# Kernel optimization log

Hardware: AMD Instinct MI355X
Metric: run time of the kernel (lower is better)

Reference implementation:

```python
"""Hybrid decoder trunk with parallel head groups (Hymba-style) mixing a causal
Conformer convolution module and stick-breaking attention.

Inputs:
  x : (BATCH, SEQ, D_MODEL) float32 residual stream
  p : (DEPTH, BATCH, SEQ, PLE_DIM) float32 per-layer input embeddings
  plus stacked per-layer parameters (leading axis DEPTH) and a final norm gain.
Output:
  (BATCH, SEQ, D_MODEL) float32

Per layer i:
  hn = RMSNorm(h)
  u  = hn @ W_in[i]  -> columns split into
       attention group: q, k, v, gate   (ATTN_DIM each, N_HEADS x HEAD_DIM)
       conv group     : glu_value, glu_gate, gate (CONV_DIM each)
  attention: stick-breaking, strictly causal, no positional encoding,
       swept in 128-query blocks; per-head RMSNorm; * silu(gate)
  conv: GLU -> causal depthwise conv (width 31) -> LayerNorm over channels ->
       swish -> pointwise projection; RMSNorm; * silu(gate)
  h = h + concat(attn, conv) @ W_out[i]
  h = h + (p[i] @ W_ple[i]) * sigmoid(RMSNorm(h) @ W_ple_gate[i])
Final RMSNorm.
"""
import jax, jax.numpy as jnp
from jax import lax
import numpy as np

D_MODEL = 1024
BATCH = 8
SEQ = 2048
DEPTH = 2

D_MIX = D_MODEL
ATTN_DIM = D_MIX // 2
CONV_DIM = D_MIX - ATTN_DIM
HEAD_DIM = 64
N_HEADS = ATTN_DIM // HEAD_DIM
CONV_WIDTH = 31
Q_BLOCK = 128
PLE_DIM = 256
D_IN = 4 * ATTN_DIM + 3 * CONV_DIM
EPS = 1e-6


def rms_norm(x, g):
    xf = x.astype(jnp.float32)
    y = xf * lax.rsqrt(jnp.mean(xf * xf, axis=-1, keepdims=True) + EPS)
    return (y * g.astype(jnp.float32)).astype(x.dtype)


def layer_norm(x, g, b):
    xf = x.astype(jnp.float32)
    mu = jnp.mean(xf, axis=-1, keepdims=True)
    xc = xf - mu
    y = xc * lax.rsqrt(jnp.mean(xc * xc, axis=-1, keepdims=True) + EPS)
    return (y * g.astype(jnp.float32) + b.astype(jnp.float32)).astype(x.dtype)


def stick_breaking_attention(q, k, v):
    """q, k, v: (B, S, H, Dh). Strictly causal stick-breaking attention.
    A[t,s] = sigmoid(z_ts) * prod_{s<j<t} (1 - sigmoid(z_tj)), s < t, computed in
    log space with a reverse cumulative sum of log(1 - beta) terms."""
    S = q.shape[1]
    scale = HEAD_DIM ** -0.5
    outs = []
    for blk in range(S // Q_BLOCK):
        q0 = blk * Q_BLOCK
        kend = q0 + Q_BLOCK
        qb = q[:, q0:kend]
        kb = k[:, :kend]
        vb = v[:, :kend]
        z = jnp.einsum('bqhd,bkhd->bhqk', qb, kb).astype(jnp.float32) * scale
        qpos = q0 + jnp.arange(Q_BLOCK)[:, None]
        kpos = jnp.arange(kend)[None, :]
        causal = kpos < qpos
        log_1m_beta = jnp.where(causal, -jax.nn.softplus(z), 0.0)
        suffix = lax.cumsum(log_1m_beta, axis=3, reverse=True) - log_1m_beta
        log_a = jax.nn.log_sigmoid(z) + suffix
        a = jnp.where(causal, jnp.exp(log_a), 0.0)
        outs.append(jnp.einsum('bhqk,bkhd->bqhd', a.astype(v.dtype), vb))
    return jnp.concatenate(outs, axis=1)


def causal_depthwise_conv(x, w, b):
    """x: (B, S, C); w: (CONV_WIDTH, C); b: (C,). Left-padded so out[t] uses x[<=t]."""
    rhs = w[:, None, :].astype(x.dtype)
    y = lax.conv_general_dilated(
        x, rhs, window_strides=(1,), padding=((CONV_WIDTH - 1, 0),),
        dimension_numbers=('NWC', 'WIO', 'NWC'), feature_group_count=x.shape[-1])
    return y + b.astype(x.dtype)


def setup_inputs(seed: int = 0) -> dict:
    key = jax.random.key(seed)
    ks = jax.random.split(key, 16)
    f32 = jnp.float32
    nrm = lambda k, shape, s: jax.random.normal(k, shape, f32) * s
    return {
        "x": nrm(ks[0], (BATCH, SEQ, D_MODEL), 1.0),
        "p": nrm(ks[1], (DEPTH, BATCH, SEQ, PLE_DIM), 1.0),
        "norm_g": 1.0 + nrm(ks[2], (DEPTH, D_MODEL), 0.02),
        "w_in": nrm(ks[3], (DEPTH, D_MODEL, D_IN), D_MODEL ** -0.5),
        "attn_out_g": 1.0 + nrm(ks[4], (DEPTH, HEAD_DIM), 0.02),
        "dw_w": nrm(ks[5], (DEPTH, CONV_WIDTH, CONV_DIM), CONV_WIDTH ** -0.5),
        "dw_b": nrm(ks[6], (DEPTH, CONV_DIM), 0.02),
        "conv_ln_g": 1.0 + nrm(ks[7], (DEPTH, CONV_DIM), 0.02),
        "conv_ln_b": nrm(ks[8], (DEPTH, CONV_DIM), 0.02),
        "w_pw": nrm(ks[9], (DEPTH, CONV_DIM, CONV_DIM), CONV_DIM ** -0.5),
        "conv_out_g": 1.0 + nrm(ks[10], (DEPTH, CONV_DIM), 0.02),
        "w_out": nrm(ks[11], (DEPTH, D_MIX, D_MODEL), D_MIX ** -0.5),
        "ple_norm_g": 1.0 + nrm(ks[12], (DEPTH, D_MODEL), 0.02),
        "w_ple_gate": nrm(ks[13], (DEPTH, D_MODEL, D_MODEL), D_MODEL ** -0.5),
        "w_ple": nrm(ks[14], (DEPTH, PLE_DIM, D_MODEL), PLE_DIM ** -0.5),
        "final_g": 1.0 + nrm(ks[15], (D_MODEL,), 0.02),
    }


def reference(x, p, norm_g, w_in, attn_out_g, dw_w, dw_b, conv_ln_g, conv_ln_b,
              w_pw, conv_out_g, w_out, ple_norm_g, w_ple_gate, w_ple, final_g):
    B, S, _ = x.shape
    split_at = np.cumsum([ATTN_DIM, ATTN_DIM, ATTN_DIM, ATTN_DIM,
                          CONV_DIM, CONV_DIM])
    h = x
    for i in range(DEPTH):
        hn = rms_norm(h, norm_g[i])
        u = hn @ w_in[i]
        q, k, v, g_attn, c_val, c_gate, g_conv = jnp.split(u, split_at, axis=-1)

        heads = lambda t: t.reshape(B, S, N_HEADS, HEAD_DIM)
        o = stick_breaking_attention(heads(q), heads(k), heads(v))
        o = rms_norm(o, attn_out_g[i]).reshape(B, S, ATTN_DIM)
        y_attn = o * jax.nn.silu(g_attn)

        c = c_val * jax.nn.sigmoid(c_gate)
        c = causal_depthwise_conv(c, dw_w[i], dw_b[i])
        c = jax.nn.silu(layer_norm(c, conv_ln_g[i], conv_ln_b[i]))
        c = c @ w_pw[i]
        y_conv = rms_norm(c, conv_out_g[i]) * jax.nn.silu(g_conv)

        y = jnp.concatenate([y_attn, y_conv], axis=-1) @ w_out[i]
        h = h + y

        gate = jax.nn.sigmoid(rms_norm(h, ple_norm_g[i]) @ w_ple_gate[i])
        h = h + (p[i].astype(h.dtype) @ w_ple[i]) * gate
    return rms_norm(h, final_g)
```

## Files before the change

kernel.hip:

```cpp
#include <hip/hip_runtime.h>
#include <hip/hip_cooperative_groups.h>
#include <cstdio>
#include <cstdint>
namespace cg = cooperative_groups;
namespace pg8 {
#define PG8_LAS __attribute__((address_space(3)))
typedef unsigned short bf16_t;
typedef short bf16x8 __attribute__((ext_vector_type(8)));
typedef float f32x4 __attribute__((ext_vector_type(4)));
typedef unsigned u32x4 __attribute__((ext_vector_type(4)));
constexpr int BM = 256, BK = 64, HALF = 128, HTB = HALF * BK * 2  , STAGE_BYTES = 8 * HTB, NXCD = 8, WGM = 8;

__host__ __device__ __forceinline__ int lds_byte(int r, int c) { const int st = (r >> 4) * 2 + (c >> 5), rr = r & 15, cc = c & 31, ob = rr * 64 + cc * 2; return st * 1024 + (ob ^ (((ob >> 9) & 1) << 5)); }
__host__ __device__ __forceinline__ void stage_rc(int b, int& R, int& C) { const int st = b / 1024, sb = b % 1024, swz = sb ^ (((sb >> 9) & 1) << 5); R = (st >> 1) * 16 + swz / 64; C = (st & 1) * 32 + (swz % 64) / 2; }
__host__ __device__ __forceinline__ int perm32(int rho) { const int n = rho >> 4, i = rho & 15; return 8 * (i >> 2) + 4 * n + (i & 3); }

struct Unit { int pm, pn; };
struct Gemm { const bf16_t* A; const bf16_t* Bt; int M, N, K; };

struct StaticOrder {
    int nM, nN, nwg, G, c;
    __host__ __device__ void init(int M, int N, int G_, int c_) { nM = M / BM; nN = N / BM; nwg = nM * nN; G = G_; c = c_; }
    __host__ __device__ bool next(int i, Unit& u) const {
        const long L = (long)i * G + c; if (L >= nwg) return false;
// ... 272 lines not shown
            for (int m = 0; m < 4; ++m) {
                const int row = u.pm * 256 + ai * 128 + wr * 64 + m * 16 + fr;
#pragma unroll
                for (int bj = 0; bj < 2; ++bj) {
                    const int col0 = u.pn * 256 + bj * 128 + wc * 32 + 8 * fq;
                    const f32x4 v0 = acc[ai][bj][m][0], v1 = acc[ai][bj][m][1];
                    u32x4 w; w[0] = pk2(v0[0], v0[1]); w[1] = pk2(v0[2], v0[3]); w[2] = pk2(v1[0], v1[1]); w[3] = pk2(v1[2], v1[3]);
                    *(u32x4*)(EB + (size_t)row * DM + col0) = w;
                }
                asm volatile("" ::: "memory");
            }
    }
};

template <bool BB> struct EpiOut {
    static constexpr bool PERM = true, AFTER_DRAIN = false; static constexpr int MID_T = 8;
    const float* base; const bf16_t* baseb; bf16_t* HB; float* ss; const float* ssC;
    __device__ __forceinline__ void mid(f32x4 (&acc)[2][2][4][2], const pg8::Unit& u) const {
        int t_ = threadIdx.x; asm volatile("" : "+v"(t_));
        const int lane = t_ & 63, fr = lane & 15, fq = lane >> 4, wid_ = __builtin_amdgcn_readfirstlane(t_ >> 6), wr = wid_ >> 2;
        f32x2 pc[2][4];
#pragma unroll
        for (int ai = 0; ai < 2; ++ai)
#pragma unroll
            for (int m = 0; m < 4; ++m) pc[ai][m] = *(const f32x2*)(ssC + (size_t)(u.pm * 256 + ai * 128 + wr * 64 + m * 16 + fr) * 8 + fq * 2);
#pragma unroll
        for (int ai = 0; ai < 2; ++ai)
#pragma unroll
            for (int m = 0; m < 4; ++m) {
                const f32x2 p = pc[ai][m];
                float s = p[0] + p[1];
                s += shx(s, 16, lane); s += shx(s, 32, lane);
                const float rs = frsq(s * (1.0f / CD) + EPS);
#pragma unroll
                for (int bj = 0; bj < 2; ++bj)
#pragma unroll
                    for (int n = 0; n < 2; ++n) acc[ai][bj][m][n] = acc[ai][bj][m][n] * rs;
            }
    }
    __device__ __forceinline__ void operator()(const f32x4 (&acc)[2][2][4][2], const pg8::Unit& u, int, int, int, int) const {
        int t_ = threadIdx.x; asm volatile("" : "+v"(t_));
        const int lane = t_ & 63, fr = lane & 15, fq = lane >> 4, wid_ = __builtin_amdgcn_readfirstlane(t_ >> 6), wr = wid_ >> 2, wc = wid_ & 3;
#pragma unroll
        for (int ai = 0; ai < 2; ++ai)
#pragma unroll
            for (int mp = 0; mp < 2; ++mp) {
                f32x4 bs[2][2][2];
#pragma unroll
                for (int mm = 0; mm < 2; ++mm)
#pragma unroll
                    for (int bj = 0; bj < 2; ++bj) {
                        const size_t off = (size_t)(u.pm * 256 + ai * 128 + wr * 64 + (2 * mp + mm) * 16 + fr) * DM + u.pn * 256 + bj * 128 + wc * 32 + 8 * fq;
                        if constexpr (BB) { const u32x4 r1 = *(const u32x4*)(baseb + off); f32x4 t0 = {bflo(r1[0]), bfhi(r1[0]), bflo(r1[1]), bfhi(r1[1])}, t1 = {bflo(r1[2]), bfhi(r1[2]), bflo(r1[3]), bfhi(r1[3])}; bs[mm][bj][0] = t0; bs[mm][bj][1] = t1; }
                        else { bs[mm][bj][0] = *(const f32x4*)(base + off); bs[mm][bj][1] = *(const f32x4*)(base + off + 4); }
                    }
#pragma unroll
                for (int mm = 0; mm < 2; ++mm) {
                    const int m = 2 * mp + mm;
                    const int row = u.pm * 256 + ai * 128 + wr * 64 + m * 16 + fr;
                    float sq = 0.f;
#pragma unroll
                    for (int bj = 0; bj < 2; ++bj) {
                        const size_t off = (size_t)row * DM + u.pn * 256 + bj * 128 + wc * 32 + 8 * fq;
                        const f32x4 h0 = bs[mm][bj][0] + acc[ai][bj][m][0], h1 = bs[mm][bj][1] + acc[ai][bj][m][1];
                        u32x4 w; w[0] = pk2(h0[0], h0[1]); w[1] = pk2(h0[2], h0[3]); w[2] = pk2(h1[0], h1[1]); w[3] = pk2(h1[2], h1[3]);
                        *(u32x4*)(HB + off) = w;
                        sq += (h0[0] * h0[0] + h0[1] * h0[1]) + (h0[2] * h0[2] + h0[3] * h0[3]) + (h1[0] * h1[0] + h1[1] * h1[1]) + (h1[2] * h1[2] + h1[3] * h1[3]);
                    }
                    sq += shx(sq, 16, lane); sq += shx(sq, 32, lane);
                    if (fq == 0) ss[(size_t)row * 16 + u.pn * 4 + wc] = sq;
                }
                asm volatile("" ::: "memory");
            }
    }
};

template <bool WF> struct EpiGate {
    static constexpr bool PERM = true, AFTER_DRAIN = false; static constexpr int MID_T = 0;
    float* out; const bf16_t* H1; const bf16_t* EB; bf16_t* HB; const float* ss_in; float* ss_out; int dummy;
    __device__ __forceinline__ void operator()(const f32x4 (&acc)[2][2][4][2], const pg8::Unit& u, int, int, int, int) const {
        int t_ = threadIdx.x; asm volatile("" : "+v"(t_));
        const int lane = t_ & 63, fr = lane & 15, fq = lane >> 4, wid_ = __builtin_amdgcn_readfirstlane(t_ >> 6), wr = wid_ >> 2, wc = wid_ & 3;
        f32x4 pp[2][4];
#pragma unroll
        for (int ai = 0; ai < 2; ++ai)
#pragma unroll
            for (int m = 0; m < 4; ++m) pp[ai][m] = *(const f32x4*)(ss_in + (size_t)(u.pm * 256 + ai * 128 + wr * 64 + m * 16 + fr) * 16 + fq * 4);
        float rsv[2][4];
#pragma unroll
        for (int ai = 0; ai < 2; ++ai)
#pragma unroll
            for (int m = 0; m < 4; ++m) {
                float s_ = (pp[ai][m][0] + pp[ai][m][1]) + (pp[ai][m][2] + pp[ai][m][3]);
                s_ += shx(s_, 16, lane); s_ += shx(s_, 32, lane);
                rsv[ai][m] = frsq(s_ * (1.0f / DM) + EPS);
            }
        asm volatile("" ::: "memory");
#pragma unroll
        for (int ai = 0; ai < 2; ++ai)
#pragma unroll
            for (int mp = 0; mp < 2; ++mp) {
                u32x4 bs[2][2], es[2][2];
#pragma unroll
                for (int mm = 0; mm < 2; ++mm)
#pragma unroll
                    for (int bj = 0; bj < 2; ++bj) {
                        const size_t off = (size_t)(u.pm * 256 + ai * 128 + wr * 64 + (2 * mp + mm) * 16 + fr) * DM + u.pn * 256 + bj * 128 + wc * 32 + 8 * fq;
                        bs[mm][bj] = *(const u32x4*)(H1 + off); es[mm][bj] = *(const u32x4*)(EB + off);
                    }
#pragma unroll
                for (int mm = 0; mm < 2; ++mm) {
                    const int m = 2 * mp + mm;
                    const int row = u.pm * 256 + ai * 128 + wr * 64 + m * 16 + fr;
                    const float rs = rsv[ai][m];
                    float sq = 0.f;
#pragma unroll
                    for (int bj = 0; bj < 2; ++bj) {
                        const size_t off = (size_t)row * DM + u.pn * 256 + bj * 128 + wc * 32 + 8 * fq;
                        const f32x4 a0 = acc[ai][bj][m][0] * rs, a1 = acc[ai][bj][m][1] * rs;
                        const u32x4 e = es[mm][bj]; const u32x4 r1 = bs[mm][bj];
                        f32x4 h0 = {bflo(r1[0]), bfhi(r1[0]), bflo(r1[1]), bfhi(r1[1])}, h1 = {bflo(r1[2]), bfhi(r1[2]), bflo(r1[3]), bfhi(r1[3])};
                        h0[0] += bflo(e[0]) * sigmoidf_(a0[0]); h0[1] += bfhi(e[0]) * sigmoidf_(a0[1]); h0[2] += bflo(e[1]) * sigmoidf_(a0[2]); h0[3] += bfhi(e[1]) * sigmoidf_(a0[3]);
                        h1[0] += bflo(e[2]) * sigmoidf_(a1[0]); h1[1] += bfhi(e[2]) * sigmoidf_(a1[1]); h1[2] += bflo(e[3]) * sigmoidf_(a1[2]); h1[3] += bfhi(e[3]) * sigmoidf_(a1[3]);
                        if constexpr (WF) { *(f32x4*)(out + off) = h0; *(f32x4*)(out + off + 4) = h1; }
                        u32x4 w; w[0] = pk2(h0[0], h0[1]); w[1] = pk2(h0[2], h0[3]); w[2] = pk2(h1[0], h1[1]); w[3] = pk2(h1[2], h1[3]);
                        *(u32x4*)(HB + off) = w;
                        sq += (h0[0] * h0[0] + h0[1] * h0[1]) + (h0[2] * h0[2] + h0[3] * h0[3]) + (h1[0] * h1[0] + h1[1] * h1[1]) + (h1[2] * h1[2] + h1[3] * h1[3]);
                    }
                    sq += shx(sq, 16, lane); sq += shx(sq, 32, lane);
                    if (fq == 0) ss_out[(size_t)row * 16 + u.pn * 4 + wc] = sq;
                }
                asm volatile("" ::: "memory");
            }
    }
};

struct SubOrder {
    int nN, nwg, nb, c;
    __device__ void init(int M, int N, int nb_, int c_) { nN = N / 256; nwg = (M / 256) * nN; nb = nb_; c = c_; }
    __device__ bool next(int i, pg8::Unit& u) const { if (c < 0 || c >= nb) return false; const int L = i * nb + c; if (L >= nwg) return false; u.pm = L / nN; u.pn = L % nN; return true; }
    __device__ __forceinline__ void a_ready(const pg8::Unit&) const {}
    __device__ __forceinline__ void done(const pg8::Unit&) const {}
};

template <bool REMAP>
__device__ __forceinline__ void tr_item(const float* W, int K, int N, bf16_t* WT, const float* g, LAS float* scr, int item, int lane, int kshift = 0) {
    const int nblk = N / 32, kb = item / nblk, nb = item % nblk, k0 = 64 * kb, n0 = 32 * nb;
    int src = n0 + (lane & 31);
    if (REMAP) { if (src >= 2048 && src < 3072) { const int jj = src - 2048; src = (jj & 1) ? 2560 + (jj >> 1) : 2048 + (jj >> 1); } }
    float wv[32];
#pragma unroll
    for (int i = 0; i < 32; ++i) { const int kk = 2 * i + (lane >> 5); wv[i] = W[(size_t)((k0 + kk + kshift) & (K - 1)) * N + src]; }
#pragma unroll
    for (int i = 0; i < 32; ++i) { const int kk = 2 * i + (lane >> 5); float v = wv[i]; if (g) v *= g[k0 + kk]; scr[kk * 33 + (lane & 31)] = v; }
    asm volatile("s_waitcnt lgkmcnt(0)" ::: "memory");
    const int c = lane & 7;
#pragma unroll
    for (int j = 0; j < 4; ++j) { const int n = (lane >> 3) + 8 * j; const LAS float* s = scr + (8 * c) * 33 + n;
        u32x4 o; o[0] = pk2(s[0 * 33], s[1 * 33]); o[1] = pk2(s[2 * 33], s[3 * 33]); o[2] = pk2(s[4 * 33], s[5 * 33]); o[3] = pk2(s[6 * 33], s[7 * 33]);
        *(u32x4*)(WT + (size_t)(n0 + n) * K + k0 + 8 * c) = o; }
    asm volatile("s_waitcnt lgkmcnt(0)" ::: "memory");
}

constexpr int AK_STRIDE = 144, AV_STRIDE = 136, A_KBYTES = 64 * AK_STRIDE, A_VBYTES = 64 * AV_STRIDE, A_BUF = 18432;
static_assert(A_KBYTES + A_VBYTES <= A_BUF, "attention LDS buffer");

constexpr int AW_BYTES = A_KBYTES + A_VBYTES;
static_assert(8 * AW_BYTES <= LDS_BYTES - 64, "attention LDS");
__device__ __forceinline__ void attn_wave(const bf16_t* U, const bf16_t* VT, bf16_t* Y, const float* aog, int b, int h, int qblk, LAS unsigned char* lds) {
    int tid = threadIdx.x; asm volatile("" : "+v"(tid));
    const int wave = __builtin_amdgcn_readfirstlane(tid >> 6), lane = tid & 63, l31 = lane & 31, hi = lane >> 5;
    const int q0 = qblk * 32, t = q0 + l31;
    const size_t trow = (size_t)(b * SEQ + t);
    bf16x8 qf[4];
    {
        const bf16_t* qp = U + trow * UP + UQ + h * HD + 8 * hi;
#pragma unroll
        for (int s = 0; s < 4; ++s) qf[s] = *(const bf16x8*)(qp + 16 * s);
    }
    f32x16 o0, o1;
#pragma unroll
    for (int i = 0; i < 16; ++i) { o0[i] = 0.f; o1[i] = 0.f; }
    float C = 1.f;
    const int ktmax = (q0 + 30) >> 6;
    const int srow = lane >> 3, sch = lane & 7;
    const bf16_t* gk = U + (size_t)(b * SEQ + srow) * UP + UK + h * HD + sch * 8;
    const bf16_t* gv = VT + ((size_t)((b * NH + h) * HD + srow)) * SEQ + sch * 8;
    LAS unsigned char* kb = lds + wave * AW_BYTES;
    LAS unsigned char* vb = kb + A_KBYTES;
    const int kwoff = srow * AK_STRIDE + sch * 16, vwoff = srow * AV_STRIDE + sch * 16;
    u32x4 kr[8], vr[8];
#pragma unroll
    for (int i = 0; i < 8; ++i) { kr[i] = *(const u32x4*)(gk + (size_t)(ktmax * 64 + 8 * i) * UP); vr[i] = *(const u32x4*)(gv + (size_t)(8 * i) * SEQ + ktmax * 64); }
    for (int kt = ktmax; kt >= 0; --kt) {
#pragma unroll
        for (int i = 0; i < 8; ++i) {
            *(LAS u32x4*)(kb + kwoff + 8 * i * AK_STRIDE) = kr[i];
            u32x2 a = {vr[i][0], vr[i][1]}, c = {vr[i][2], vr[i][3]};
            *(LAS u32x2*)(vb + vwoff + 8 * i * AV_STRIDE) = a; *(LAS u32x2*)(vb + vwoff + 8 * i * AV_STRIDE + 8) = c;
        }
        if (kt > 0) {
#pragma unroll
            for (int i = 0; i < 8; ++i) { kr[i] = *(const u32x4*)(gk + (size_t)((kt - 1) * 64 + 8 * i) * UP); vr[i] = *(const u32x4*)(gv + (size_t)(8 * i) * SEQ + (kt - 1) * 64); }
        }
        {
            f32x16 p0, p1;
#pragma unroll
            for (int i = 0; i < 16; ++i) { p0[i] = 0.f; p1[i] = 0.f; }
#pragma unroll
            for (int s = 0; s < 4; ++s) {
                const bf16x8 ka = *(const LAS bf16x8*)(kb + l31 * AK_STRIDE + 32 * s + 16 * hi);
                const bf16x8 kc = *(const LAS bf16x8*)(kb + (32 + l31) * AK_STRIDE + 32 * s + 16 * hi);
                p0 = MFMA32(ka, qf[s], p0); p1 = MFMA32(kc, qf[s], p1);
            }
            const int lim0 = t - (64 * kt + 4 * hi), lim1 = lim0 - 32;
            const bool diag = (64 * kt + 63 >= q0);
            f32x16 m0, m1;
            float G0[4], G1[4];
#pragma unroll
            for (int g = 0; g < 4; ++g) {
                float s0 = 1.f, s1 = 1.f;
#pragma unroll
                for (int i = 0; i < 4; ++i) {
                    const int r = 4 * g + i, cr = i + 8 * g;
                    const float e0 = fexp2(fminf(p0[r], 100.f)), e1 = fexp2(fminf(p1[r], 100.f));
                    float r0 = frcp(1.0f + e0), r1 = frcp(1.0f + e1);
                    float b0 = e0 * r0, b1 = e1 * r1;
                    if (diag) { const bool v0 = cr < lim0, v1 = cr < lim1; r0 = v0 ? r0 : 1.f; b0 = v0 ? b0 : 0.f; r1 = v1 ? r1 : 1.f; b1 = v1 ? b1 : 0.f; }
                    m0[r] = r0; m1[r] = r1; p0[r] = b0; p1[r] = b1; s0 *= r0; s1 *= r1;
                }
                G0[g] = s0; G1[g] = s1;
            }
            float X0[4], X1[4];
#pragma unroll
            for (int g = 0; g < 4; ++g) { X0[g] = shx(G0[g], 32, lane); X1[g] = shx(G1[g], 32, lane); }
            float run = C;
#pragma unroll
            for (int g = 3; g >= 0; --g) {
                float a = hi == 0 ? run * X1[g] : run;
#pragma unroll
                for (int i = 3; i >= 0; --i) { const int r = 4 * g + i; const float w = a * p1[r]; a *= m1[r]; p1[r] = w; }
                run *= G1[g] * X1[g];
            }
#pragma unroll
            for (int g = 3; g >= 0; --g) {
                float a = hi == 0 ? run * X0[g] : run;
#pragma unroll
                for (int i = 3; i >= 0; --i) { const int r = 4 * g + i; const float w = a * p0[r]; a *= m0[r]; p0[r] = w; }
                run *= G0[g] * X0[g];
            }
            C = run;
#pragma unroll
            for (int kh = 0; kh < 2; ++kh)
#pragma unroll
                for (int sh = 0; sh < 2; ++sh) {
                    u32x4 xw;
                    if (kh == 0) { xw[0] = pk2(p0[8 * sh + 0], p0[8 * sh + 1]); xw[1] = pk2(p0[8 * sh + 2], p0[8 * sh + 3]); xw[2] = pk2(p0[8 * sh + 4], p0[8 * sh + 5]); xw[3] = pk2(p0[8 * sh + 6], p0[8 * sh + 7]); }
                    else         { xw[0] = pk2(p1[8 * sh + 0], p1[8 * sh + 1]); xw[1] = pk2(p1[8 * sh + 2], p1[8 * sh + 3]); xw[2] = pk2(p1[8 * sh + 4], p1[8 * sh + 5]); xw[3] = pk2(p1[8 * sh + 6], p1[8 * sh + 7]); }
                    const bf16x8 xf = __builtin_bit_cast(bf16x8, xw);
                    const int koff = 2 * (32 * kh + 16 * sh + 4 * hi);
                    {
                        const LAS unsigned char* vp = vb + l31 * AV_STRIDE + koff;
                        const u32x2 lo = *(const LAS u32x2*)vp, hh = *(const LAS u32x2*)(vp + 16);
                        u32x4 vw = {lo[0], lo[1], hh[0], hh[1]};
                        o0 = MFMA32(__builtin_bit_cast(bf16x8, vw), xf, o0);
                    }
                    {
                        const LAS unsigned char* vp = vb + (32 + l31) * AV_STRIDE + koff;
                        const u32x2 lo = *(const LAS u32x2*)vp, hh = *(const LAS u32x2*)(vp + 16);
                        u32x4 vw = {lo[0], lo[1], hh[0], hh[1]};
                        o1 = MFMA32(__builtin_bit_cast(bf16x8, vw), xf, o1);
                    }
                }
        }
        if (__builtin_amdgcn_ballot_w64(C > 9.094947e-13f) == 0ull) break;
    }
    float sq = 0.f;
#pragma unroll
    for (int i = 0; i < 16; ++i) sq += o0[i] * o0[i] + o1[i] * o1[i];
    sq += shx(sq, 32, lane);
    const float rs = frsq(sq * (1.0f / HD) + EPS);
    const bf16_t* sgp = U + trow * UP + USGA + h * HD;
    bf16_t* yp = Y + trow * DM + 512 + h * HD;
#pragma unroll
    for (int dt = 0; dt < 2; ++dt)
#pragma unroll
        for (int g = 0; g < 4; ++g) {
            const int d0 = 32 * dt + 8 * g + 4 * hi;
            const f32x4 gn = *(const f32x4*)(aog + d0);
            const u32x2 sg = *(const u32x2*)(sgp + d0);
            float v0, v1, v2, v3;
            if (dt == 0) { v0 = o0[4 * g + 0]; v1 = o0[4 * g + 1]; v2 = o0[4 * g + 2]; v3 = o0[4 * g + 3]; }
            else         { v0 = o1[4 * g + 0]; v1 = o1[4 * g + 1]; v2 = o1[4 * g + 2]; v3 = o1[4 * g + 3]; }
            u32x2 w;
            w[0] = pk2(v0 * rs * gn[0] * bflo(sg[0]), v1 * rs * gn[1] * bfhi(sg[0]));
            w[1] = pk2(v2 * rs * gn[2] * bflo(sg[1]), v3 * rs * gn[3] * bfhi(sg[1]));
            *(u32x2*)(yp + d0) = w;
        }
}

constexpr int CT = 32, C_XH = 0, C_XH_BYTES = (CT + 30) * 1024, C_CO = C_XH_BYTES, C_CO_BYTES = CT * CD * 4;
static_assert(C_CO + C_CO_BYTES <= LDS_BYTES, "conv LDS map");

__device__ __forceinline__ void convpre_unit(const bf16_t* U, bf16_t* C2, const float* dww, const float* dwb, const float* lng, const float* lnb, int cu, LAS unsigned char* lds) {
    int tid = threadIdx.x; asm volatile("" : "+v"(tid));
    const int wave = __builtin_amdgcn_readfirstlane(tid >> 6), lane = tid & 63;
    const int r0 = cu * CT, b = r0 >> 11, s0 = r0 & 2047;
    __syncthreads();
    for (int i = tid; i < (CT + 30) * 64; i += 512) {
        const int row = i >> 6, ch = i & 63, s = s0 - 30 + row;
        u32x4 v = {0u, 0u, 0u, 0u};
        if (s >= 0) v = *(const u32x4*)(U + (size_t)(b * SEQ + s) * UP + UGLU + ch * 8);
        *(LAS u32x4*)(lds + C_XH + row * 1024 + ch * 16) = v;
    }
    __syncthreads();
    {
        const int chp = tid & 255, tg = tid >> 8;
        f32x2 w2[CWID];
#pragma unroll
        for (int j = 0; j < CWID; ++j) w2[j] = *(const f32x2*)(dww + (size_t)j * CD + 2 * chp);
        const f32x2 bias = *(const f32x2*)(dwb + 2 * chp);
        const LAS unsigned char* xp = lds + C_XH + (tg * 16) * 1024 + chp * 4;
        f32x2 xv[16 + CWID - 1];
#pragma unroll
        for (int i = 0; i < 16 + CWID - 1; ++i) { const unsigned xu = *(const LAS unsigned*)(xp + i * 1024); f32x2 t2 = {bflo(xu), bfhi(xu)}; xv[i] = t2; }
#pragma unroll
        for (int tt = 0; tt < 16; ++tt) {
            f32x2 a = bias;
#pragma unroll
            for (int j = 0; j < CWID; ++j) a = a + w2[j] * xv[tt + j];
            *(LAS f32x2*)(lds + C_CO + (tg * 16 + tt) * 2048 + chp * 8) = a;
        }
    }
    __syncthreads();
    {
        const f32x4 g0 = *(const f32x4*)(lng + lane * 4), g1 = *(const f32x4*)(lng + 256 + lane * 4);
        const f32x4 b0 = *(const f32x4*)(lnb + lane * 4), b1 = *(const f32x4*)(lnb + 256 + lane * 4);
#pragma unroll
        for (int tt = 0; tt < 4; ++tt) {
            const int tl = wave * 4 + tt;
            f32x4 v0 = *(const LAS f32x4*)(lds + C_CO + tl * 2048 + lane * 16), v1 = *(const LAS f32x4*)(lds + C_CO + tl * 2048 + 1024 + lane * 16);
            const float mean = wave_sum((v0[0] + v0[1]) + (v0[2] + v0[3]) + (v1[0] + v1[1]) + (v1[2] + v1[3]), lane) * (1.0f / CD);
            v0 = v0 - mean; v1 = v1 - mean;
            const float var = wave_sum((v0[0] * v0[0] + v0[1] * v0[1]) + (v0[2] * v0[2] + v0[3] * v0[3]) + (v1[0] * v1[0] + v1[1] * v1[1]) + (v1[2] * v1[2] + v1[3] * v1[3]), lane) * (1.0f / CD);
            const float rs = frsq(var + EPS);
            v0 = v0 * rs * g0 + b0; v1 = v1 * rs * g1 + b1;
            u32x2 wa, wb;
            wa[0] = pk2(siluf_(v0[0]), siluf_(v0[1])); wa[1] = pk2(siluf_(v0[2]), siluf_(v0[3]));
            wb[0] = pk2(siluf_(v1[0]), siluf_(v1[1])); wb[1] = pk2(siluf_(v1[2]), siluf_(v1[3]));
            bf16_t* cp = C2 + (size_t)(r0 + tl) * CD + lane * 4;
            *(u32x2*)cp = wa; *(u32x2*)(cp + 256) = wb;
        }
    }
}

#define XB_TMO      128
#define XB_XCNT(j)  (256  + 64 * (j))
#define XB_XSUB(j)  (1280 + 64 * (j))
#define XB_XGEN(j)  (2304 + 64 * (j))
#define XB_TOP      3328
#define XB_TOPGEN   3392
#define XCD_BAR_WORDS 3456
#define XB_SPIN_CAP (1u << 18)

__device__ __forceinline__ unsigned xb_ld(unsigned* p)              { return __hip_atomic_load(p, __ATOMIC_RELAXED, __HIP_MEMORY_SCOPE_AGENT); }
__device__ __forceinline__ unsigned xb_add(unsigned* p, unsigned v) { return __hip_atomic_fetch_add(p, v, __ATOMIC_RELAXED, __HIP_MEMORY_SCOPE_AGENT); }
__device__ __forceinline__ unsigned xb_xcc_id() { return (unsigned)__builtin_amdgcn_s_getreg((3 << 11) | 20) & 0xFu; }
#define XB_SPIN(cond, bar) do { unsigned _sp = 0; while (cond) { __builtin_amdgcn_s_sleep(1); \
    if ((++_sp & 255u) == 0u) { if (xb_ld(&(bar)[XB_TMO])) break; if (_sp > XB_SPIN_CAP) { atomicAdd(&(bar)[XB_TMO], 1u); break; } } } } while (0)

struct XcdBarrier {
    unsigned* bar; unsigned x;
    volatile LAS unsigned* st;
};

__device__ __forceinline__ XcdBarrier xcd_barrier_post(unsigned* bar, volatile LAS unsigned* st) {
    XcdBarrier b; b.bar = bar; b.x = xb_xcc_id(); b.st = st;
    if (threadIdx.x == 0) (void)xb_add(&bar[XB_XCNT(b.x)], 1u);
    return b;
}
__device__ __forceinline__ void xcd_barrier_complete(unsigned* bar, unsigned x, unsigned& nloc, unsigned& nx) {
    const unsigned G = gridDim.x * gridDim.y * gridDim.z;
    unsigned sum, cnt, mine, sp = 0u;
    for (;;) {
        sum = 0u; cnt = 0u; mine = 0u;
#pragma unroll
        for (unsigned j = 0; j < 16; ++j) { const unsigned c = xb_ld(&bar[XB_XCNT(j)]); sum += c; cnt += (c > 0u) ? 1u : 0u; mine = (j == x) ? c : mine; }
        if (sum == G) break;
        __builtin_amdgcn_s_sleep(1);
        if ((++sp & 255u) == 0u) { if (xb_ld(&bar[XB_TMO])) break; if (sp > XB_SPIN_CAP) { atomicAdd(&bar[XB_TMO], 1u); break; } }
    }
    nloc = mine > 0u ? mine : 1u; nx = cnt > 0u ? cnt : 1u;
}

__device__ __forceinline__ void xcd_barrier(const XcdBarrier& b) {
    asm volatile("s_waitcnt vmcnt(0)" ::: "memory");
    __syncthreads();
    if (threadIdx.x == 0) {
        unsigned* bar = b.bar;
        __builtin_amdgcn_s_waitcnt(0);
        unsigned nloc = b.st[0], nx = b.st[1];
        if (nloc == 0u) { xcd_barrier_complete(bar, b.x, nloc, nx); b.st[0] = nloc; b.st[1] = nx; }
        const unsigned old = xb_add(&bar[XB_XSUB(b.x)], 1u);
        const unsigned gen = old / nloc;
        if (old + 1u == (gen + 1u) * nloc) {
            __builtin_amdgcn_fence(__ATOMIC_RELEASE, "agent");
            asm volatile("s_waitcnt vmcnt(0)" ::: "memory");
            const unsigned og = xb_add(&bar[XB_TOP], 1u);
            const unsigned tg = og / nx;
            if (og + 1u == (tg + 1u) * nx) xb_add(&bar[XB_TOPGEN], 1u);
            else XB_SPIN(xb_ld(&bar[XB_TOPGEN]) == tg, bar);
            __builtin_amdgcn_fence(__ATOMIC_ACQUIRE, "agent");
            xb_add(&bar[XB_XGEN(b.x)], 1u);
            asm volatile("s_waitcnt vmcnt(0)" ::: "memory");
        } else {
            XB_SPIN(xb_ld(&bar[XB_XGEN(b.x)]) == gen, bar);
            __builtin_amdgcn_fence(__ATOMIC_ACQUIRE, "agent");
            asm volatile("s_waitcnt vmcnt(0)" ::: "memory");
        }
    }
    __syncthreads();
}

struct Params { const float* in[16]; float* out; unsigned char* ws; int ph_lo, ph_hi; };

template <int ph>
__device__ __forceinline__ void run_phase(const Params& P, LAS unsigned char* lds) {
    const int G = gridDim.x, bid = blockIdx.x;
    unsigned char* ws = P.ws;
    const float* x = P.in[0];
    float* out = P.out;
    bf16_t* HB = (bf16_t*)(ws + WS_HB); bf16_t* H1B = (bf16_t*)(ws + WS_H1B); bf16_t* Ub = (bf16_t*)(ws + WS_U); bf16_t* VT = (bf16_t*)(ws + WS_VT); bf16_t* Yb = (bf16_t*)(ws + WS_Y);
    bf16_t* C2 = (bf16_t*)(ws + WS_C2); bf16_t* EB = (bf16_t*)(ws + WS_EB);
    float* ssA = (float*)(ws + WS_SSA); float* ssB = (float*)(ws + WS_SSB); float* ssC = (float*)(ws + WS_SSC);
    int tid = threadIdx.x; asm volatile("" : "+v"(tid));
    const int lane = tid & 63, wave = __builtin_amdgcn_readfirstlane(tid >> 6);
    const int gw = bid * 8 + wave, NGW = G * 8;
    if constexpr (ph == 0) {
        LAS float* scr = (LAS float*)(lds + wave * 16384);
        for (int it = gw; it < 2 * 3072; it += NGW) {
            const int l = it / 3072; int r = it - l * 3072;
            unsigned char* wb = ws + (size_t)l * W_LAYER;
            if (r < 1792) { tr_item<true>(P.in[3] + (size_t)l * DM * DIN, DM, DIN, (bf16_t*)(wb + W_IN), P.in[2] + l * DM, scr, r, lane); continue; } r -= 1792;
            if (r < 128) { tr_item<false>(P.in[9] + (size_t)l * CD * CD, CD, CD, (bf16_t*)(wb + W_PW), nullptr, scr, r, lane); continue; } r -= 128;
            if (r < 512) { tr_item<false>(P.in[11] + (size_t)l * DM * DM, DM, DM, (bf16_t*)(wb + W_OUT), nullptr, scr, r, lane, 512); continue; } r -= 512;
            if (r < 512) { tr_item<false>(P.in[13] + (size_t)l * DM * DM, DM, DM, (bf16_t*)(wb + W_PG), P.in[12] + l * DM, scr, r, lane); continue; } r -= 512;
            tr_item<false>(P.in[14] + (size_t)l * PLE * DM, PLE, DM, (bf16_t*)(wb + W_PLE), nullptr, scr, r, lane);
        }
        for (int row = gw; row < MT; row += 2 * NGW) {
            const int row2 = row + NGW;
            const f32x4* xr = (const f32x4*)(x + (size_t)row * DM) + lane;
            const f32x4* xr2 = (const f32x4*)(x + (size_t)(row2 < MT ? row2 : row) * DM) + lane;
            f32x4 va[4], vb[4];
#pragma unroll
            for (int j = 0; j < 4; ++j) { va[j] = xr[64 * j]; vb[j] = xr2[64 * j]; }
            u32x2* ob = (u32x2*)(HB + (size_t)row * DM) + lane;
            float s = 0.f, s2 = 0.f;
#pragma unroll
            for (int j = 0; j < 4; ++j) { const f32x4 v = va[j]; s += (v[0] * v[0] + v[1] * v[1]) + (v[2] * v[2] + v[3] * v[3]); u32x2 w; w[0] = pk2(v[0], v[1]); w[1] = pk2(v[2], v[3]); ob[64 * j] = w; }
            s = wave_sum(s, lane);
            if (lane < 16) ssA[(size_t)row * 16 + lane] = (lane == 0) ? s : 0.f;
            if (row2 < MT) {
                u32x2* ob2 = (u32x2*)(HB + (size_t)row2 * DM) + lane;
#pragma unroll
                for (int j = 0; j < 4; ++j) { const f32x4 v = vb[j]; s2 += (v[0] * v[0] + v[1] * v[1]) + (v[2] * v[2] + v[3] * v[3]); u32x2 w; w[0] = pk2(v[0], v[1]); w[1] = pk2(v[2], v[3]); ob2[64 * j] = w; }
                s2 = wave_sum(s2, lane);
                if (lane < 16) ssA[(size_t)row2 * 16 + lane] = (lane == 0) ? s2 : 0.f;
            }
        }
        {
            const f32x4* pp = (const f32x4*)P.in[1]; u32x2* pb = (u32x2*)(ws + WS_PB);
            const int NV = 2 * MT * PLE / 4, stp = G * 512;
            for (int i = bid * 512 + tid; i < NV; i += 4 * stp) {
                f32x4 v[4];
#pragma unroll
                for (int j = 0; j < 4; ++j) { const int ii = i + j * stp; v[j] = pp[ii < NV ? ii : i]; }
#pragma unroll
                for (int j = 0; j < 4; ++j) { const int ii = i + j * stp; if (ii < NV) { u32x2 w; w[0] = pk2(v[j][0], v[j][1]); w[1] = pk2(v[j][2], v[j][3]); pb[ii] = w; } }
            }
        }
    } else if constexpr (ph == NPHASE - 1) {
        const float* fg = P.in[15];
        for (int row = gw; row < MT; row += 2 * NGW) {
            const int row2 = row + NGW; const bool has2 = row2 < MT; const int r2 = has2 ? row2 : row;
            const u32x4* hr = (const u32x4*)(HB + (size_t)row * DM) + lane; const u32x4* hr2 = (const u32x4*)(HB + (size_t)r2 * DM) + lane;
            const u32x4 a0 = hr[0], a1 = hr[64], b0 = hr2[0], b1 = hr2[64];
            const float p1 = (lane < 16) ? ssA[(size_t)row * 16 + lane] : 0.f, p2 = (lane < 16) ? ssA[(size_t)r2 * 16 + lane] : 0.f;
            const f32x4 g0 = *(const f32x4*)(fg + 8 * lane), g1 = *(const f32x4*)(fg + 8 * lane + 4), g2 = *(const f32x4*)(fg + 512 + 8 * lane), g3 = *(const f32x4*)(fg + 512 + 8 * lane + 4);
            const float rs = frsq(wave_sum(p1, lane) * (1.0f / DM) + EPS), rs2 = frsq(wave_sum(p2, lane) * (1.0f / DM) + EPS);
            float* o = out + (size_t)row * DM + 8 * lane;
            { f32x4 t0 = {bflo(a0[0]), bfhi(a0[0]), bflo(a0[1]), bfhi(a0[1])}, t1 = {bflo(a0[2]), bfhi(a0[2]), bflo(a0[3]), bfhi(a0[3])}, t2 = {bflo(a1[0]), bfhi(a1[0]), bflo(a1[1]), bfhi(a1[1])}, t3 = {bflo(a1[2]), bfhi(a1[2]), bflo(a1[3]), bfhi(a1[3])};
              *(f32x4*)o = t0 * rs * g0; *(f32x4*)(o + 4) = t1 * rs * g1; *(f32x4*)(o + 512) = t2 * rs * g2; *(f32x4*)(o + 516) = t3 * rs * g3; }
            if (has2) {
                float* o2 = out + (size_t)row2 * DM + 8 * lane;
                f32x4 t0 = {bflo(b0[0]), bfhi(b0[0]), bflo(b0[1]), bfhi(b0[1])}, t1 = {bflo(b0[2]), bfhi(b0[2]), bflo(b0[3]), bfhi(b0[3])}, t2 = {bflo(b1[0]), bfhi(b1[0]), bflo(b1[1]), bfhi(b1[1])}, t3 = {bflo(b1[2]), bfhi(b1[2]), bflo(b1[3]), bfhi(b1[3])};
                *(f32x4*)o2 = t0 * rs2 * g0; *(f32x4*)(o2 + 4) = t1 * rs2 * g1; *(f32x4*)(o2 + 512) = t2 * rs2 * g2; *(f32x4*)(o2 + 516) = t3 * rs2 * g3;
            }
        }
    } else {
        constexpr int l = (ph - 1) / 5, k = (ph - 1) % 5;
        unsigned char* wb = ws + (size_t)l * W_LAYER;
        if constexpr (k == 0) {
            pg8::Gemm g{HB, (const bf16_t*)(wb + W_IN), MT, DIN - CD, DM}; pg8::StaticOrder S; S.init(MT, DIN - CD, G, bid);
            EpiIn E{Ub, VT, ssA, 0};
            pg8::gemm_phase<EpiIn, pg8::StaticOrder, true, true>(lds, g, S, E, threadIdx.x);
        } else if constexpr (k == 1) {
            const float* aog = P.in[4] + l * HD;
            const float* dww = P.in[5] + (size_t)l * CWID * CD; const float* dwb = P.in[6] + l * CD;
            const float* lng = P.in[7] + l * CD; const float* lnb = P.in[8] + l * CD;
            const int nb0 = G / 2; const bool gcu = bid < nb0;
            {
                pg8::Gemm g{HB, (const bf16_t*)(wb + W_IN) + (size_t)(DIN - CD) * DM, MT, CD, DM}; SubOrder S; S.init(MT, CD, nb0, bid);
                EpiIn E{Ub, VT, ssA, 12};
                pg8::gemm_phase<EpiIn, SubOrder, true, true>(lds, g, S, E, threadIdx.x);
            }
            __syncthreads();
            constexpr int NITEM = NB * NH * (SEQ / 32);
            const int n0 = (NITEM * 5 / 8) / nb0, n1 = (NITEM - n0 * nb0) / (G - nb0);
            const int i_lo = gcu ? bid * n0 : n0 * nb0 + (bid - nb0) * n1;
            const int i_hi = gcu ? i_lo + n0 : ((bid == G - 1) ? NITEM : i_lo + n1);
#pragma unroll 1
            for (int rep_ = 0; rep_ < ((PROBE_DUP & 2) ? 2 : 1); ++rep_) {
#pragma unroll 1
                for (int item = i_lo + wave; item < i_hi; item += 8) {
                    const int bh = item >> 6, qblk = item & 63;
                    attn_wave(Ub, VT, Yb, aog, bh >> 3, bh & 7, qblk, lds);
                }
            }
            __syncthreads();
            if (!gcu) {
#pragma unroll 1
                for (int rep_ = 0; rep_ < ((PROBE_DUP & 4) ? 2 : 1); ++rep_)
#pragma unroll 1
                    for (int cu = bid - nb0; cu < MT / CT; cu += G - nb0) convpre_unit(Ub, C2, dww, dwb, lng, lnb, cu, lds);
            }
            __syncthreads();
        } else if constexpr (k == 2) {
            const int nb0 = G / 2;
            {
                pg8::Gemm g{C2, (const bf16_t*)(wb + W_PW), MT, CD, CD}; SubOrder S; S.init(MT, CD, nb0, bid);
                EpiPw E{Ub, Yb, P.in[10] + l * CD, ssC};
                pg8::gemm_phase<EpiPw, SubOrder, true, true>(lds, g, S, E, threadIdx.x);
            }
            {
                pg8::Gemm g{(const bf16_t*)(ws + WS_PB) + (size_t)l * MT * PLE, (const bf16_t*)(wb + W_PLE), MT, DM, PLE}; SubOrder S; S.init(MT, DM, G - nb0, bid - nb0);
                EpiE E{EB};
                int t2 = threadIdx.x; asm volatile("" : "+v"(t2));
                pg8::gemm_phase<EpiE, SubOrder, true, true>(lds, g, S, E, t2);
            }
        } else if constexpr (k == 3) {
            pg8::Gemm g{Yb, (const bf16_t*)(wb + W_OUT), MT, DM, DM}; pg8::StaticOrder S; S.init(MT, DM, G, bid);
            EpiOut<(l > 0)> E{x, HB, H1B, ssB, ssC};
            pg8::gemm_phase<EpiOut<(l > 0)>, pg8::StaticOrder, true, true>(lds, g, S, E, threadIdx.x);
        } else {
            pg8::Gemm g{H1B, (const bf16_t*)(wb + W_PG), MT, DM, DM}; pg8::StaticOrder S; S.init(MT, DM, G, bid);
            EpiGate<false> E{out, H1B, EB, HB, ssB, ssA, 0};
            pg8::gemm_phase<EpiGate<false>, pg8::StaticOrder, true, true>(lds, g, S, E, threadIdx.x);
            if constexpr ((PROBE_DUP & 128) != 0) { int t3 = threadIdx.x; asm volatile("" : "+v"(t3)); pg8::gemm_phase<EpiGate<false>, pg8::StaticOrder, true, true>(lds, g, S, E, t3); }
        }
    }
}

__global__ void __launch_bounds__(512, 2) fwd(Params P) {
    extern __shared__ __attribute__((aligned(16))) unsigned char lds_raw[];
    LAS unsigned char* lds = (LAS unsigned char*)lds_raw;
    const int lo = P.ph_lo, hi = P.ph_hi;
    volatile LAS unsigned* st = (volatile LAS unsigned*)(lds + LDS_BYTES - 64);
    if (threadIdx.x < 16) st[threadIdx.x] = 0u;
    __syncthreads();
    const XcdBarrier bar = xcd_barrier_post((unsigned*)(P.ws + WS_CTL), st);
#define PROBE_PH(k) ((((PROBE_DUP) & 8) && (k) == 0) || (((PROBE_DUP) & 1) && (k) == 1) || (((PROBE_DUP) & 32) && ((k) == 3 || (k) == 8)) || (((PROBE_DUP) & 16) && (k) == 4))
#define SEAM() do { if (hi > NPHASE) cg::this_grid().sync(); else xcd_barrier(bar); } while (0)
#define PHASE(k) if (lo <= (k) && (k) < hi) { run_phase<(k)>(P, lds); if constexpr (PROBE_PH(k)) { __syncthreads(); run_phase<(k)>(P, lds); } \
        if constexpr (((PROBE_DUP) & 64) != 0) { SEAM(); } if ((k) + 1 < hi) SEAM(); }
    PHASE(0) PHASE(1) PHASE(2) PHASE(3) PHASE(4) PHASE(5) PHASE(6) PHASE(7) PHASE(8) PHASE(9) PHASE(10) PHASE(11)
    if constexpr (((PROBE_DUP) & 256) != 0) { SEAM(); PHASE(0) PHASE(1) PHASE(2) PHASE(3) PHASE(4) PHASE(5) PHASE(6) PHASE(7) PHASE(8) PHASE(9) PHASE(10) PHASE(11) }
#undef PHASE
#undef SEAM
}

#ifndef MK_N_LAUNCHES
#define MK_N_LAUNCHES 1
#endif
extern "C" void kernel_launch(void* const* d_in, const int* in_sizes, int n_in, void* d_out, int out_size, void* d_ws, size_t ws_size, hipStream_t stream) {
    static int grid = 0;
    if (grid == 0) {
        if (n_in != 16 || out_size != MT * DM || ws_size < WS_END) { fprintf(stderr, "kernel_launch: unexpected shapes (n_in %d, out %d, ws %zu)\n", n_in, out_size, ws_size); grid = -1; return; }
        int dev = 0, cus = 0, per_cu = 0;
        (void)hipGetDevice(&dev);
        (void)hipDeviceGetAttribute(&cus, hipDeviceAttributeMultiprocessorCount, dev);
        if (hipFuncSetAttribute((const void*)fwd, hipFuncAttributeMaxDynamicSharedMemorySize, LDS_BYTES) != hipSuccess) { fprintf(stderr, "kernel_launch: hipFuncSetAttribute failed\n"); grid = -1; return; }
        if (hipOccupancyMaxActiveBlocksPerMultiprocessor(&per_cu, (const void*)fwd, 512, LDS_BYTES) != hipSuccess || per_cu < 1) { fprintf(stderr, "kernel_launch: occupancy query says %d\n", per_cu); per_cu = 1; }
        (void)hipGetLastError();
        grid = cus * 1;
        if (grid <= 0) grid = 256;
    }
    if (grid < 0) return;
    if (hipMemsetAsync((unsigned char*)d_ws + WS_CTL, 0, CTL_BYTES, stream) != hipSuccess) { fprintf(stderr, "kernel_launch: memset of barrier words failed\n"); return; }
    Params p{};
    for (int i = 0; i < 16; ++i) p.in[i] = (const float*)d_in[i];
    p.out = (float*)d_out; p.ws = (unsigned char*)d_ws;
#if MK_N_LAUNCHES == 1
    p.ph_lo = 0; p.ph_hi = NPHASE;
    void* args[] = {&p};
    hipError_t e = hipLaunchCooperativeKernel((const void*)fwd, dim3(grid), dim3(512), args, LDS_BYTES, stream);
    if (e != hipSuccess) fprintf(stderr, "kernel_launch: cooperative launch failed: %s (grid %d)\n", hipGetErrorString(e), grid);
#else
    for (int ph = 0; ph < NPHASE; ++ph) {
        p.ph_lo = ph; p.ph_hi = ph + 1;
        hipLaunchKernelGGL(fwd, dim3(grid), dim3(512), LDS_BYTES, stream, p);
    }
#endif
}
```

Measured before the change: 708.8 us.

## Software-pipeline conv halo loads across units and rebalance attention/conv block split

```diff
diff --git a/kernel.hip b/kernel.hip
--- a/kernel.hip
+++ b/kernel.hip
@@ -598,40 +598,55 @@
 constexpr int CT = 32, C_XH = 0, C_XH_BYTES = (CT + 30) * 1024, C_CO = C_XH_BYTES, C_CO_BYTES = CT * CD * 4;
 static_assert(C_CO + C_CO_BYTES <= LDS_BYTES, "conv LDS map");
 
-__device__ __forceinline__ void convpre_unit(const bf16_t* U, bf16_t* C2, const float* dww, const float* dwb, const float* lng, const float* lnb, int cu, LAS unsigned char* lds) {
+__device__ __forceinline__ void convpre_units(const bf16_t* U, bf16_t* C2, const float* dww, const float* dwb, const float* lng, const float* lnb, int cu0, int cstride, int ncu, LAS unsigned char* lds) {
     int tid = threadIdx.x; asm volatile("" : "+v"(tid));
     const int wave = __builtin_amdgcn_readfirstlane(tid >> 6), lane = tid & 63;
-    const int r0 = cu * CT, b = r0 >> 11, s0 = r0 & 2047;
+    if (cu0 >= ncu) return;
+    const int chp = tid & 255, tg = tid >> 8;
+    f32x2 w2[CWID];
+#pragma unroll
+    for (int j = 0; j < CWID; ++j) w2[j] = *(const f32x2*)(dww + (size_t)j * CD + 2 * chp);
+    const f32x2 bias = *(const f32x2*)(dwb + 2 * chp);
+    const f32x4 g0 = *(const f32x4*)(lng + lane * 4), g1 = *(const f32x4*)(lng + 256 + lane * 4);
+    const f32x4 b0 = *(const f32x4*)(lnb + lane * 4), b1 = *(const f32x4*)(lnb + 256 + lane * 4);
+    constexpr int NCH = (CT + 30) * 64, NLD = (NCH + 511) / 512;
+    u32x4 hreg[NLD];
+    auto halo_load = [&](int cu) {
+        const int r0 = cu * CT, b = r0 >> 11, s0 = r0 & 2047;
+#pragma unroll
+        for (int q = 0; q < NLD; ++q) {
+            const int i = tid + q * 512, row = i >> 6, ch = i & 63, s = s0 - 30 + row;
+            u32x4 v = {0u, 0u, 0u, 0u};
+            if (i < NCH && s >= 0) v = *(const u32x4*)(U + (size_t)(b * SEQ + s) * UP + UGLU + ch * 8);
+            hreg[q] = v;
+        }
+    };
+    auto halo_store = [&]() {
+#pragma unroll
+        for (int q = 0; q < NLD; ++q) { const int i = tid + q * 512; if (i < NCH) *(LAS u32x4*)(lds + C_XH + (i >> 6) * 1024 + (i & 63) * 16) = hreg[q]; }
+    };
     __syncthreads();
-    for (int i = tid; i < (CT + 30) * 64; i += 512) {
-        const int row = i >> 6, ch = i & 63, s = s0 - 30 + row;
-        u32x4 v = {0u, 0u, 0u, 0u};
-        if (s >= 0) v = *(const u32x4*)(U + (size_t)(b * SEQ + s) * UP + UGLU + ch * 8);
-        *(LAS u32x4*)(lds + C_XH + row * 1024 + ch * 16) = v;
-    }
-    __syncthreads();
-    {
-        const int chp = tid & 255, tg = tid >> 8;
-        f32x2 w2[CWID];
-#pragma unroll
-        for (int j = 0; j < CWID; ++j) w2[j] = *(const f32x2*)(dww + (size_t)j * CD + 2 * chp);
-        const f32x2 bias = *(const f32x2*)(dwb + 2 * chp);
-        const LAS unsigned char* xp = lds + C_XH + (tg * 16) * 1024 + chp * 4;
-        f32x2 xv[16 + CWID - 1];
-#pragma unroll
-        for (int i = 0; i < 16 + CWID - 1; ++i) { const unsigned xu = *(const LAS unsigned*)(xp + i * 1024); f32x2 t2 = {bflo(xu), bfhi(xu)}; xv[i] = t2; }
-#pragma unroll
-        for (int tt = 0; tt < 16; ++tt) {
-            f32x2 a = bias;
-#pragma unroll
-            for (int j = 0; j < CWID; ++j) a = a + w2[j] * xv[tt + j];
-            *(LAS f32x2*)(lds + C_CO + (tg * 16 + tt) * 2048 + chp * 8) = a;
-        }
-    }
-    __syncthreads();
-    {
-        const f32x4 g0 = *(const f32x4*)(lng + lane * 4), g1 = *(const f32x4*)(lng + 256 + lane * 4);
-        const f32x4 b0 = *(const f32x4*)(lnb + lane * 4), b1 = *(const f32x4*)(lnb + 256 + lane * 4);
+    halo_load(cu0); halo_store();
+#pragma unroll 1
+    for (int cu = cu0; cu < ncu; cu += cstride) {
+        const int r0 = cu * CT, nxt = cu + cstride;
+        __syncthreads();
+        if (nxt < ncu) halo_load(nxt);
+        {
+            const LAS unsigned char* xp = lds + C_XH + (tg * 16) * 1024 + chp * 4;
+            f32x2 xv[16 + CWID - 1];
+#pragma unroll
+            for (int i = 0; i < 16 + CWID - 1; ++i) { const unsigned xu = *(const LAS unsigned*)(xp + i * 1024); f32x2 t2 = {bflo(xu), bfhi(xu)}; xv[i] = t2; }
+#pragma unroll
+            for (int tt = 0; tt < 16; ++tt) {
+                f32x2 a = bias;
+#pragma unroll
+                for (int j = 0; j < CWID; ++j) a = a + w2[j] * xv[tt + j];
+                *(LAS f32x2*)(lds + C_CO + (tg * 16 + tt) * 2048 + chp * 8) = a;
+            }
+        }
+        __syncthreads();
+        if (nxt < ncu) halo_store();
 #pragma unroll
         for (int tt = 0; tt < 4; ++tt) {
             const int tl = wave * 4 + tt;
@@ -812,7 +827,7 @@
             }
             __syncthreads();
             constexpr int NITEM = NB * NH * (SEQ / 32);
-            const int n0 = (NITEM * 5 / 8) / nb0, n1 = (NITEM - n0 * nb0) / (G - nb0);
+            const int n0 = (NITEM / 2) / nb0, n1 = (NITEM - n0 * nb0) / (G - nb0);
             const int i_lo = gcu ? bid * n0 : n0 * nb0 + (bid - nb0) * n1;
             const int i_hi = gcu ? i_lo + n0 : ((bid == G - 1) ? NITEM : i_lo + n1);
 #pragma unroll 1
@@ -826,9 +841,7 @@
             __syncthreads();
             if (!gcu) {
 #pragma unroll 1
-                for (int rep_ = 0; rep_ < ((PROBE_DUP & 4) ? 2 : 1); ++rep_)
-#pragma unroll 1
-                    for (int cu = bid - nb0; cu < MT / CT; cu += G - nb0) convpre_unit(Ub, C2, dww, dwb, lng, lnb, cu, lds);
+                for (int rep_ = 0; rep_ < ((PROBE_DUP & 4) ? 2 : 1); ++rep_) convpre_units(Ub, C2, dww, dwb, lng, lnb, bid - nb0, G - nb0, MT / CT, lds);
             }
             __syncthreads();
         } else if constexpr (k == 2) {
```

After: 706.0 us. No clear change (-0.4%).
